# Performance work log

Measured on AMD Instinct MI355X. Metric: run time of the kernel, lower is better.

## Reference

```python
import jax, jax.numpy as jnp
from jax import lax
import numpy as np

D_MODEL = 1024
BATCH = 16
SEQ = 256
DEPTH = 1
DEC_BATCH = 8
DEC_SEQ = 1024

GRID_W = 64
CHUNK = 128
EPS = 1e-6
SSD_WIDTH = D_MODEL
SSD_HEAD_DIM = 64
SSD_HEADS = SSD_WIDTH // SSD_HEAD_DIM
SSD_GROUPS = 4
SSD_STATE = 128
CONV_K = 3
CONV_CH = SSD_WIDTH + 2 * SSD_GROUPS * SSD_STATE
RET_HEADS = 8
RET_QK_DIM = 64
RET_V_DIM = 128
RET_QK_WIDTH = RET_HEADS * RET_QK_DIM
RET_V_WIDTH = RET_HEADS * RET_V_DIM
MIX_WIDTH = SSD_WIDTH + RET_V_WIDTH
ROPE_BASE = 10000.0
IN_COLS = SSD_WIDTH + CONV_CH + 2 * SSD_HEADS + 2 * RET_QK_WIDTH + 2 * RET_V_WIDTH


def _rms(x, w):
    xf = x.astype(jnp.float32)
    y = xf * lax.rsqrt(jnp.mean(xf * xf, axis=-1, keepdims=True) + EPS)
    return (y * w).astype(x.dtype)


def _dwconv(x, w, b):
    y = lax.conv_general_dilated(x, w[:, None, :].astype(x.dtype), (1,),
                                 [(CONV_K // 2, CONV_K // 2)],
                                 dimension_numbers=('NWC', 'WIO', 'NWC'),
                                 feature_group_count=x.shape[-1])
    return y + b.astype(x.dtype)


def _grid_angles(L):
    rows = L // GRID_W
    row = jnp.repeat(jnp.arange(rows, dtype=jnp.float32), GRID_W)
    col = jnp.tile(jnp.arange(GRID_W, dtype=jnp.float32), rows)
    half = RET_QK_DIM // 2
    inv = ROPE_BASE ** (-jnp.arange(0, half, 2, dtype=jnp.float32) / half)
    return row[:, None] * inv, col[:, None] * inv


def _rot(x, ang):
    x1, x2 = jnp.split(x, 2, axis=-1)
    c = jnp.cos(ang)[None, :, None, :]
    s = jnp.sin(ang)[None, :, None, :]
    return jnp.concatenate([x1 * c - x2 * s, x2 * c + x1 * s], axis=-1)


def _grid_rope(x, angles):
    xr, xc = jnp.split(x, 2, axis=-1)
    return jnp.concatenate([_rot(xr, angles[0]), _rot(xc, angles[1])], axis=-1)


def _chunk_scan(q, k, v, log_a, s0):
    Bsz, L, H, _ = q.shape
    P = v.shape[-1]
    nc = L // CHUNK

    def to_chunks(t):
        return jnp.moveaxis(t.reshape((Bsz, nc, CHUNK) + t.shape[2:]), 1, 0)

    causal = jnp.tril(jnp.ones((CHUNK, CHUNK), dtype=bool))[None, :, :, None]

    def step(s, inp):
        qi, ki, vi, ai = inp
        cum = jnp.cumsum(ai, axis=1)
        seg = cum[:, :, None, :] - cum[:, None, :, :]
        decay = jnp.where(causal, jnp.exp(jnp.where(causal, seg, 0.0)), 0.0)
        scores = jnp.einsum('bihn,bjhn->bijh', qi, ki) * decay
        y = (jnp.einsum('bijh,bjhp->bihp', scores, vi)
             + jnp.einsum('bihn,bhnp->bihp', qi, s) * jnp.exp(cum)[..., None])
        tail = jnp.exp(cum[:, -1:, :] - cum)
        s_new = (s * jnp.exp(cum[:, -1, :])[:, :, None, None]
                 + jnp.einsum('bjhn,bjhp,bjh->bhnp', ki, vi, tail))
        return s_new, y

    s_fin, ys = lax.scan(step, s0, (to_chunks(q), to_chunks(k), to_chunks(v), to_chunks(log_a)))
    y = jnp.moveaxis(ys, 0, 1).reshape(Bsz, L, H, P)
    return y, s_fin


def _bidir(q, k_f, k_b, v, la_f, la_b, s0_f, s0_b):
    y_f, s_f = _chunk_scan(q, k_f, v, la_f, s0_f)
    fl = lambda t: jnp.flip(t, axis=1)
    y_b, s_b = _chunk_scan(fl(q), fl(k_b), fl(v), fl(la_b), s0_b)
    return y_f + fl(y_b), s_f, s_b


def _mixer(h, s0_ssd, s0_ret, angles, w_in, conv_w, conv_b, A_log, dt_bias, D_skip,
           ssd_norm_w, ret_decay, ret_norm_w, w_out):
    f32 = jnp.float32
    Bsz, L, _ = h.shape
    u = h @ w_in
    sizes = [SSD_WIDTH, CONV_CH, 2 * SSD_HEADS, RET_QK_WIDTH, RET_QK_WIDTH, RET_V_WIDTH]
    z, xbc, dt_raw, q, k, v, g = jnp.split(u, [int(i) for i in np.cumsum(sizes)], axis=-1)

    xbc = jax.nn.silu(_dwconv(xbc, conv_w, conv_b))
    gn = SSD_GROUPS * SSD_STATE
    xs, Bm, Cm = jnp.split(xbc, [SSD_WIDTH, SSD_WIDTH + gn], axis=-1)
    xs = xs.reshape(Bsz, L, SSD_HEADS, SSD_HEAD_DIM).astype(f32)
    rep = SSD_HEADS // SSD_GROUPS
    Bm = jnp.repeat(Bm.reshape(Bsz, L, SSD_GROUPS, SSD_STATE).astype(f32), rep, axis=2)
    Cm = jnp.repeat(Cm.reshape(Bsz, L, SSD_GROUPS, SSD_STATE).astype(f32), rep, axis=2)
    dt = jax.nn.softplus(dt_raw.reshape(Bsz, L, 2, SSD_HEADS).astype(f32) + dt_bias.astype(f32))
    log_a = dt * (-jnp.exp(A_log.astype(f32)))
    k_dir = Bm[:, :, None] * dt[..., None]
    y_s, sf, sb = _bidir(Cm, k_dir[:, :, 0], k_dir[:, :, 1], xs, log_a[:, :, 0], log_a[:, :, 1],
                         s0_ssd[:, 0].astype(f32), s0_ssd[:, 1].astype(f32))
    y_s = (y_s + D_skip.astype(f32)[:, None] * xs).reshape(Bsz, L, SSD_WIDTH)
    y_s = _rms(y_s * jax.nn.silu(z.astype(f32)), ssd_norm_w)

    qr = q.reshape(Bsz, L, RET_HEADS, RET_QK_DIM).astype(f32)
    kr = k.reshape(Bsz, L, RET_HEADS, RET_QK_DIM).astype(f32) * (RET_QK_DIM ** -0.5)
    if angles is not None:
        qr = _grid_rope(qr, angles)
        kr = _grid_rope(kr, angles)
    vr = v.reshape(Bsz, L, RET_HEADS, RET_V_DIM).astype(f32)
    lam = -jnp.exp(ret_decay.astype(f32))
    la_f = jnp.broadcast_to(lam[0], (Bsz, L, RET_HEADS))
    la_b = jnp.broadcast_to(lam[1], (Bsz, L, RET_HEADS))
    y_r, rf, rb = _bidir(qr, kr, kr, vr, la_f, la_b,
                         s0_ret[:, 0].astype(f32), s0_ret[:, 1].astype(f32))
    mu = jnp.mean(y_r, axis=-1, keepdims=True)
    var = jnp.mean(jnp.square(y_r - mu), axis=-1, keepdims=True)
    y_r = ((y_r - mu) * lax.rsqrt(var + EPS)).reshape(Bsz, L, RET_V_WIDTH)
    y_r = y_r * ret_norm_w * jax.nn.silu(g.astype(f32))

    mix = jnp.concatenate([y_s, y_r], axis=-1).astype(h.dtype)
    out = mix @ w_out
    return out, jnp.stack([sf, sb], axis=1), jnp.stack([rf, rb], axis=1)


def _layer(x, cond, s0_ssd, s0_ret, angles, w_mod, b_mod, norm_pre_w, norm_post_w, w_in,
           conv_w, conv_b, A_log, dt_bias, D_skip, ssd_norm_w, ret_decay, ret_norm_w, w_out):
    mod = jax.nn.silu(cond) @ w_mod + b_mod
    shift, scale, gate = jnp.split(mod, 3, axis=-1)
    h = _rms(x, norm_pre_w) * (1 + scale[:, None, :]) + shift[:, None, :]
    out, s_ssd, s_ret = _mixer(h.astype(x.dtype), s0_ssd, s0_ret, angles, w_in, conv_w, conv_b,
                               A_log, dt_bias, D_skip, ssd_norm_w, ret_decay, ret_norm_w, w_out)
    y = x + gate[:, None, :] * _rms(out, norm_post_w)
    return y.astype(x.dtype), s_ssd, s_ret


def setup_inputs(seed: int = 0) -> dict:
    key = jax.random.key(seed)
    ks = jax.random.split(key, 20)
    f32 = jnp.float32
    nrm = lambda k, s: jax.random.normal(k, s, f32)
    dt = jnp.exp(jax.random.uniform(ks[12], (DEPTH, 2, SSD_HEADS), f32)
                 * (jnp.log(0.1) - jnp.log(0.001)) + jnp.log(0.001))
    gammas = 1.0 - 2.0 ** (-5.0 - jnp.arange(RET_HEADS, dtype=f32))
    ret_base = jnp.log(-jnp.log(gammas))
    return {
        'x_prompt': nrm(ks[0], (BATCH, SEQ, D_MODEL)),
        'x_sample': nrm(ks[1], (DEC_BATCH, DEC_SEQ, D_MODEL)),
        'state_ssd': 0.1 * nrm(ks[2], (DEC_BATCH, DEPTH, 2, SSD_HEADS, SSD_STATE, SSD_HEAD_DIM)),
        'state_ret': 0.1 * nrm(ks[3], (DEC_BATCH, DEPTH, 2, RET_HEADS, RET_QK_DIM, RET_V_DIM)),
        'c': nrm(ks[4], (DEC_BATCH, D_MODEL)),
        'c_ctx': nrm(ks[5], (D_MODEL,)),
        'w_mod': nrm(ks[6], (DEPTH, D_MODEL, 3 * D_MODEL)) * D_MODEL ** -0.5,
        'b_mod': 0.02 * nrm(ks[7], (DEPTH, 3 * D_MODEL)),
        'norm_pre_w': 1.0 + 0.02 * nrm(ks[8], (DEPTH, D_MODEL)),
        'norm_post_w': 1.0 + 0.02 * nrm(ks[9], (DEPTH, D_MODEL)),
        'w_in': nrm(ks[10], (DEPTH, D_MODEL, IN_COLS)) * D_MODEL ** -0.5,
        'conv_w': nrm(ks[11], (DEPTH, CONV_K, CONV_CH)) * CONV_K ** -0.5,
        'conv_b': 0.02 * nrm(ks[13], (DEPTH, CONV_CH)),
        'ssd_A_log': jnp.log(jax.random.uniform(ks[14], (DEPTH, 2, SSD_HEADS), f32, 1.0, 16.0)),
        'ssd_dt_bias': dt + jnp.log(-jnp.expm1(-dt)),
        'ssd_D': 1.0 + 0.02 * nrm(ks[15], (DEPTH, SSD_HEADS)),
        'ssd_norm_w': 1.0 + 0.02 * nrm(ks[16], (DEPTH, SSD_WIDTH)),
        'ret_decay': ret_base + 0.01 * nrm(ks[17], (DEPTH, 2, RET_HEADS)),
        'ret_norm_w': 1.0 + 0.02 * nrm(ks[18], (DEPTH, RET_V_WIDTH)),
        'w_out': nrm(ks[19], (DEPTH, MIX_WIDTH, D_MODEL)) * MIX_WIDTH ** -0.5,
    }


def reference(x_prompt, x_sample, state_ssd, state_ret, c, c_ctx, w_mod, b_mod, norm_pre_w,
              norm_post_w, w_in, conv_w, conv_b, ssd_A_log, ssd_dt_bias, ssd_D, ssd_norm_w,
              ret_decay, ret_norm_w, w_out):
    angles = _grid_angles(x_sample.shape[1])
    nb = x_prompt.shape[0]
    zeros_ssd = jnp.zeros((nb, 2, SSD_HEADS, SSD_STATE, SSD_HEAD_DIM), jnp.float32)
    zeros_ret = jnp.zeros((nb, 2, RET_HEADS, RET_QK_DIM, RET_V_DIM), jnp.float32)
    yp, ys = x_prompt, x_sample
    ssd_states, ret_states = [], []
    for l in range(DEPTH):
        p = (w_mod[l], b_mod[l], norm_pre_w[l], norm_post_w[l], w_in[l], conv_w[l], conv_b[l],
             ssd_A_log[l], ssd_dt_bias[l], ssd_D[l], ssd_norm_w[l], ret_decay[l], ret_norm_w[l],
             w_out[l])
        yp, s_ssd, s_ret = _layer(yp, c_ctx[None, :], zeros_ssd, zeros_ret, None, *p)
        ys, _, _ = _layer(ys, c, state_ssd[:, l], state_ret[:, l], angles, *p)
        ssd_states.append(s_ssd)
        ret_states.append(s_ret)
    new_state_ssd = jnp.stack(ssd_states, axis=1)
    new_state_ret = jnp.stack(ret_states, axis=1)
    return (yp, ys, new_state_ssd, new_state_ret)
```

## Files before the change

### kernel.hip

```cpp
#include <hip/hip_runtime.h>
#include <hip/hip_cooperative_groups.h>
#include <cstdio>
namespace cg = cooperative_groups;

typedef unsigned short u16;
typedef __bf16 bf16v2 __attribute__((ext_vector_type(2)));
typedef float f32v2 __attribute__((ext_vector_type(2)));
typedef short s16x4 __attribute__((ext_vector_type(4)));
using bf16x8 = __attribute__((ext_vector_type(8))) short;
using f32x16 = __attribute__((ext_vector_type(16))) float;
using u32x4 = __attribute__((ext_vector_type(4))) unsigned;
#define DI __device__ __forceinline__
#define MFMA32(a, b, c) __builtin_amdgcn_mfma_f32_32x32x16_bf16((a), (b), (c), 0, 0, 0)

constexpr int NTOK = 12288;
constexpr int NPR = 4096;
constexpr int DM = 1024;
constexpr int INC = 6176;
constexpr int UC = 6144;
#ifndef PROBE
#define PROBE 0
#endif
constexpr int THREADS = 512;
constexpr int SMEM_BYTES = 152 * 1024;
// ... 447 lines not shown
    u32x4 o[4];
#pragma unroll
    for (int i = 0; i < 4; ++i) {
      const unsigned pu[4] = {r[i][0], r[i][1], r[i][2], r[i][3]}, cu[4] = {r[i + 1][0], r[i + 1][1], r[i + 1][2], r[i + 1][3]},
                     nu[4] = {r[i + 2][0], r[i + 2][1], r[i + 2][2], r[i + 2][3]};
      unsigned ov[4];
#pragma unroll
      for (int e2 = 0; e2 < 4; ++e2) {
        const float v0 = w0[2 * e2] * lo_bf(pu[e2]) + w1[2 * e2] * lo_bf(cu[e2]) + w2[2 * e2] * lo_bf(nu[e2]) + bs[2 * e2];
        const float v1 = w0[2 * e2 + 1] * hi_bf(pu[e2]) + w1[2 * e2 + 1] * hi_bf(cu[e2]) + w2[2 * e2 + 1] * hi_bf(nu[e2]) + bs[2 * e2 + 1];
        ov[e2] = pack2(silu_f(v0), silu_f(v1));
      }
      o[i] = u32x4{ov[0], ov[1], ov[2], ov[3]};
    }
    __syncthreads();
#pragma unroll
    for (int i = 0; i < 4; ++i) *(u32x4*)(up + (ptrdiff_t)i * UC) = o[i];
  }
}

constexpr int SC_ARR = 143360;
constexpr int SC_ITEM = SC_ARR + 5632;
constexpr int SC_CW = SC_ARR + 6144;

template <int W>
DI void issue_rows(const u16* __restrict__ u, u32x4* r, const int ucol, const int tok0) {
  constexpr int PC = W / 8, RS = THREADS / PC, NI = 128 / RS;
  const int tid = otid();
  const int c8 = tid % PC, r0 = tid / PC;
  const u16* base = u + (size_t)(tok0 + r0) * UC + ucol + c8 * 8;
#pragma unroll
  for (int i = 0; i < NI; ++i) r[i] = *(const u32x4*)(base + (size_t)i * (RS * UC));
}
template <int W, bool WITHV, bool WITHW>
DI void finish_rows(const u32x4* r, u16* dst, u16* dstw, const int ld, const float* wgt) {
  constexpr int PC = W / 8, RS = THREADS / PC, NI = 128 / RS;
  const int tid = otid();
  const int c8 = tid % PC, r0 = tid / PC;
#pragma unroll
  for (int i = 0; i < NI; ++i) {
    const int row = r0 + RS * i;
    if (WITHV) *(u32x4*)(dst + row * ld + c8 * 8) = r[i];
    if (WITHW) {
      const float wg = wgt[row];
      const unsigned xu[4] = {r[i][0], r[i][1], r[i][2], r[i][3]};
      unsigned o[4];
#pragma unroll
      for (int e = 0; e < 4; ++e) o[e] = pack2(lo_bf(xu[e]) * wg, hi_bf(xu[e]) * wg);
      *(uint4*)(dstw + row * ld + c8 * 8) = make_uint4(o[0], o[1], o[2], o[3]);
    }
  }
}
DI void issue_qk(const u16* __restrict__ u, u32x4* r, const int ucol, const int tok0) {
  const int tid = otid();
  const int row = tid >> 2, pp = tid & 3;
  const int pa = (pp & 1) + (pp >> 1) * 4;
  const u16* up = u + (size_t)(tok0 + row) * UC + ucol;
  r[0] = *(const u32x4*)(up + pa * 8);
  r[1] = *(const u32x4*)(up + pa * 8 + 16);
}
DI void finish_qk(const u32x4* r, const float4* tb, u16* dst, const int ld, const bool rope, const float scale) {
  const int tid = otid();
  const int row = tid >> 2, pp = tid & 3;
  const int pa = (pp & 1) + (pp >> 1) * 4, pb = pa + 2;
  const unsigned au[4] = {r[0][0], r[0][1], r[0][2], r[0][3]}, bu[4] = {r[1][0], r[1][1], r[1][2], r[1][3]};
  const float tf[16] = {tb[0].x, tb[0].y, tb[0].z, tb[0].w, tb[1].x, tb[1].y, tb[1].z, tb[1].w,
                        tb[2].x, tb[2].y, tb[2].z, tb[2].w, tb[3].x, tb[3].y, tb[3].z, tb[3].w};
  float o1[8], o2[8];
#pragma unroll
  for (int e = 0; e < 8; ++e) {
    const float x1 = (e & 1) ? hi_bf(au[e >> 1]) : lo_bf(au[e >> 1]);
    const float x2 = (e & 1) ? hi_bf(bu[e >> 1]) : lo_bf(bu[e >> 1]);
    const float cs = rope ? tf[2 * e] : 1.f, sn = rope ? tf[2 * e + 1] : 0.f;
    o1[e] = (x1 * cs - x2 * sn) * scale;
    o2[e] = (x2 * cs + x1 * sn) * scale;
  }
  *(uint4*)(dst + row * ld + pa * 8) = make_uint4(pack2(o1[0], o1[1]), pack2(o1[2], o1[3]), pack2(o1[4], o1[5]), pack2(o1[6], o1[7]));
  *(uint4*)(dst + row * ld + pb * 8) = make_uint4(pack2(o2[0], o2[1]), pack2(o2[2], o2[3]), pack2(o2[4], o2[5]), pack2(o2[6], o2[7]));
}
template <int N, int P, bool SSD>
__device__ __forceinline__ void scan_item(const Params& p, char* smem, const int stream, const int b, const int hd, const int unit0, int* qctr, int* s_item) {
  constexpr int LQ = N + 8, LV = P + 8;
  constexpr int PT = P / 64, NKS = N / 16, NT = N / 32;
  constexpr int NQ = SSD ? 4 : 2;
  u16* Qs = (u16*)smem;
  u16* Ks = Qs + 128 * LQ;
  u16* Vs = Ks + 128 * LQ;
  u16* Vw = Vs + 128 * LV;
  u16* SfT = Vw + 128 * LV;
  u16* SbT = SfT + P * LQ;
  float* dtf = (float*)(smem + SC_ARR);
  float* dtb = dtf + 128;
  float* cumf = dtb + 128;
  float* cumb = cumf + 128;
  float* ecf = cumb + 128;
  float* ecb = ecf + 128;
  float* wgt = ecb + 128;
  float* fct = (float*)(smem + SC_CW);

  int tid_ = threadIdx.x;
  asm volatile("" : "+v"(tid_));
  const int tid = tid_, lane = tid & 63, w = __builtin_amdgcn_readfirstlane(tid >> 6), l31 = lane & 31, h = lane >> 5;
  const int strip = w & 3, half = w >> 2;
  const int ntile = w % NT, ptile = w / NT;
  const int q4 = (lane & 15) >> 2, p4 = lane & 3, blk = (lane >> 4) & 1;
  const int L = stream ? 1024 : 256, nc = L / 128;
  const int seqbase = stream ? NPR + b * 1024 : b * 256;
  char* wsb = p.ws;
  asm volatile("" : "+s"(wsb));
  const u16* u = (const u16*)(wsb + OFF_U);
  const float* dtraw = (const float*)(wsb + OFF_DT);
  u16* mix = (u16*)(wsb + OFF_MIX);
  float* ssq = (float*)(wsb + OFF_SSQ);
  uint2* dump = (uint2*)(wsb + OFF_DUMP);
  const float4* ropetab = (const float4*)(wsb + OFF_ROPE);

  float Dh = 0.f, lamf = 0.f, lamb = 0.f, bias_d = 0.f, A_d = 0.f;
  const int grp = hd >> 2;
  if (SSD) {
    Dh = p.ssd_D[hd];
    const int d = w & 1;
    bias_d = p.dt_bias[d * 16 + hd];
    A_d = expf(p.A_log[d * 16 + hd]);
  } else {
    lamf = -expf(p.ret_decay[hd]);
    lamb = -expf(p.ret_decay[8 + hd]);
  }

  u32x4 rq[NQ], rk[NQ], rx[4];
  uint2 rdump[4];
  float4 rt[4];
  float rd0 = 0.f, rd1 = 0.f;

  auto issue_loads = [&](const int c, const int sweep) {
    const int tok0 = seqbase + c * 128, t0 = c * 128;
    if (sweep) {
      const uint2* dp = dump + ((size_t)(unit0 + c) * 8 + w) * 256;
#pragma unroll
      for (int g = 0; g < 4; ++g) rdump[g] = dp[g * 64 + lane];
    }
    if (SSD) {
      if (sweep) issue_rows<128>(u, rq, 2560 + grp * 128, tok0);
      issue_rows<128>(u, rk, 2048 + grp * 128, tok0);
      issue_rows<64>(u, rx, 1024 + hd * 64, tok0);
      if (w < 2) {
        const int ol = otid() & 63;
        const int sj0 = (w & 1) ? 127 - 2 * ol : 2 * ol, sj1 = (w & 1) ? 126 - 2 * ol : 2 * ol + 1;
        rd0 = dtraw[(size_t)(tok0 + sj0) * 32 + w * 16 + hd];
        rd1 = dtraw[(size_t)(tok0 + sj1) * 32 + w * 16 + hd];
      }
    } else {
      if (sweep) issue_qk(u, rq, 3072 + hd * 64, tok0);
      issue_qk(u, rk, 3584 + hd * 64, tok0);
      issue_rows<128>(u, rx, 4096 + hd * 128, tok0);
      if (stream) {
        const int ot = otid();
        const int row = ot >> 2, pp = ot & 3;
        const float4* tp = ropetab + ((size_t)(t0 + row) * 32 + (pp >> 1) * 16 + (pp & 1) * 8) / 2;
#pragma unroll
        for (int i = 0; i < 4; ++i) rt[i] = tp[i];
      }
    }
  };

  auto finish_loads = [&](const int c, const int sweep) {
    if (SSD) {
      if (w < 2) {
        const int ol = otid() & 63;
        const int sj0 = (w & 1) ? 127 - 2 * ol : 2 * ol, sj1 = (w & 1) ? 126 - 2 * ol : 2 * ol + 1;
        const float raw0 = rd0 + bias_d, raw1 = rd1 + bias_d;
        const float dt0 = fmaxf(raw0, 0.f) + __logf(1.f + __expf(-fabsf(raw0)));
        const float dt1 = fmaxf(raw1, 0.f) + __logf(1.f + __expf(-fabsf(raw1)));
        const float la0 = -dt0 * A_d, la1 = -dt1 * A_d;
        float s = la0 + la1;
#pragma unroll
        for (int d = 1; d < 64; d <<= 1) {
          const float t = __shfl_up(s, d);
          if (lane >= d) s += t;
        }
        const float tot = __shfl(s, 63);
        const float c1 = s, c0 = s - la1;
        float* dta = w ? dtb : dtf;
        float* cua = w ? cumb : cumf;
        float* eca = w ? ecb : ecf;
        dta[sj0] = dt0; dta[sj1] = dt1;
        cua[sj0] = c0; cua[sj1] = c1;
        eca[sj0] = __expf(c0); eca[sj1] = __expf(c1);
        if (w == sweep) {
          wgt[sj0] = dt0 * __expf(tot - c0);
          wgt[sj1] = dt1 * __expf(tot - c1);
        }
      }
    } else {
      if (tid < 128) {
        const float cf = (float)(tid + 1) * lamf, cb = (float)(128 - tid) * lamb;
        dtf[tid] = 1.f; dtb[tid] = 1.f;
        cumf[tid] = cf; cumb[tid] = cb;
        ecf[tid] = __expf(cf); ecb[tid] = __expf(cb);
        wgt[tid] = sweep ? __expf((float)tid * lamb) : __expf((float)(127 - tid) * lamf);
      }
    }
    __syncthreads();
    if (sweep) {
      const int ot = otid();
      const int s = ot >> 7, j = ot & 127;
      float val = 0.f;
      if (j < s * 32) val = dtf[j] * __expf(cumf[s * 32 - 1] - cumf[j]);
      else if (j >= s * 32 + 32) val = dtb[j] * __expf(cumb[s * 32 + 32] - cumb[j]);
      fct[ot] = val;
    }
    if (SSD) {
      if (sweep) finish_rows<128, true, false>(rq, Qs, nullptr, LQ, nullptr);
      finish_rows<128, true, false>(rk, Ks, nullptr, LQ, nullptr);
      if (sweep) finish_rows<64, true, true>(rx, Vs, Vw, LV, wgt);
      else finish_rows<64, false, true>(rx, Vs, Vw, LV, wgt);
    } else {
      if (sweep) finish_qk(rq, rt, Qs, LQ, stream != 0, 1.f);
      finish_qk(rk, rt, Ks, LQ, stream != 0, 0.125f);
      if (sweep) finish_rows<128, true, true>(rx, Vs, Vw, LV, wgt);
      else finish_rows<128, false, true>(rx, Vs, Vw, LV, wgt);
    }
    if (sweep) {
#pragma unroll
      for (int g = 0; g < 4; ++g) *(uint2*)(SfT + (ptile * 32 + l31) * LQ + ntile * 32 + 8 * g + 4 * h) = rdump[g];
    }
    __syncthreads();
  };

  auto state_update = [&](f32x16& S, const float dec) {
#pragma unroll
    for (int r = 0; r < 16; ++r) S[r] *= dec;
    const u16* ka0 = Ks + (8 * h + q4) * LQ + ntile * 32 + 16 * blk + 4 * p4;
    const u16* vb0 = Vw + (8 * h + q4) * LV + ptile * 32 + 16 * blk + 4 * p4;
    s16x4 ta[8][2], tb[8][2];
#pragma unroll
    for (int ks = 0; ks < 8; ++ks) {
      ta[ks][0] = tr_read(ka0 + ks * 16 * LQ);
      ta[ks][1] = tr_read(ka0 + ks * 16 * LQ + 4 * LQ);
      tb[ks][0] = tr_read(vb0 + ks * 16 * LV);
      tb[ks][1] = tr_read(vb0 + ks * 16 * LV + 4 * LV);
    }
    __builtin_amdgcn_sched_barrier(0);
#pragma unroll
    for (int ks = 0; ks < 8; ++ks) S = MFMA32(cat8(ta[ks][0], ta[ks][1]), cat8(tb[ks][0], tb[ks][1]), S);
    __builtin_amdgcn_sched_barrier(0);
  };

  auto load_state = [&](f32x16& S, const int dir) {
    if (stream) {
      const float* sp = SSD ? p.state_ssd + ((size_t)((b * 2 + dir) * 16 + hd)) * 128 * 64
                            : p.state_ret + ((size_t)((b * 2 + dir) * 8 + hd)) * 64 * 128;
#pragma unroll
      for (int r = 0; r < 16; ++r) S[r] = sp[(ntile * 32 + crow(r, h)) * P + ptile * 32 + l31];
    } else {
#pragma unroll
      for (int r = 0; r < 16; ++r) S[r] = 0.f;
    }
  };
  auto store_state = [&](const f32x16& S, const int dir) {
    if (!stream) {
      float* op = SSD ? p.out + (size_t)NTOK * DM + ((size_t)((b * 2 + dir) * 16 + hd)) * 128 * 64
                      : p.out + (size_t)NTOK * DM + (size_t)16 * 2 * 16 * 128 * 64 + ((size_t)((b * 2 + dir) * 8 + hd)) * 64 * 128;
#pragma unroll
      for (int r = 0; r < 16; ++r) op[(ntile * 32 + crow(r, h)) * P + ptile * 32 + l31] = S[r];
    }
  };

  f32x16 S;
  issue_loads(0, 0);
  load_state(S, 0);
#pragma unroll 1
  for (int c = 0; c < nc; ++c) {
    finish_loads(c, 0);
    {
      uint2* dp = dump + ((size_t)(unit0 + c) * 8 + w) * 256;
#pragma unroll
      for (int g = 0; g < 4; ++g) dp[g * 64 + lane] = make_uint2(pack2(S[4 * g], S[4 * g + 1]), pack2(S[4 * g + 2], S[4 * g + 3]));
    }
    if (c + 1 < nc) issue_loads(c + 1, 0);
    else {
      issue_loads(nc - 1, 1);
#pragma unroll
      for (int g = 0; g < 4; ++g) rdump[g] = make_uint2(pack2(S[4 * g], S[4 * g + 1]), pack2(S[4 * g + 2], S[4 * g + 3]));
    }
    state_update(S, __expf(cumf[127]));
    __syncthreads();
  }
  store_state(S, 0);

  load_state(S, 1);
#pragma unroll
  for (int g = 0; g < 4; ++g)
    *(uint2*)(SbT + (ptile * 32 + l31) * LQ + ntile * 32 + 8 * g + 4 * h) =
        make_uint2(pack2(S[4 * g], S[4 * g + 1]), pack2(S[4 * g + 2], S[4 * g + 3]));
  int nextq = 0;
#pragma unroll 1
  for (int c = nc - 1; c >= 0; --c) {
    const int tok0 = seqbase + c * 128;
    finish_loads(c, 1);
    if (c == 0 && threadIdx.x == 0) nextq = atomicAdd(qctr, 1);
    if (c > 0) issue_loads(c - 1, 1);

    const u16* qrow = Qs + (strip * 32 + l31) * LQ + h * 8;
    f32x16 Y[PT];
#pragma unroll
    for (int pt = 0; pt < PT; ++pt) {
      const int prow = (half * PT + pt) * 32 + l31;
      bf16x8 fq[NKS], fs[NKS];
      {
#pragma unroll
        for (int ks = 0; ks < NKS; ++ks) {
          fq[ks] = *(const bf16x8*)(qrow + ks * 16);
          fs[ks] = *(const bf16x8*)(SfT + prow * LQ + ks * 16 + h * 8);
        }
        __builtin_amdgcn_sched_barrier(0);
        f32x16 a1;
#pragma unroll
        for (int r = 0; r < 16; ++r) a1[r] = 0.f;
#pragma unroll
        for (int ks = 0; ks < NKS; ++ks) a1 = MFMA32(fq[ks], fs[ks], a1);
        __builtin_amdgcn_sched_barrier(0);
#pragma unroll
        for (int ks = 0; ks < NKS; ++ks) fs[ks] = *(const bf16x8*)(SbT + prow * LQ + ks * 16 + h * 8);
#pragma unroll
        for (int g = 0; g < 4; ++g) {
          const float4 ef = *(const float4*)(ecf + strip * 32 + 8 * g + 4 * h);
          Y[pt][4 * g + 0] = ef.x * a1[4 * g + 0];
          Y[pt][4 * g + 1] = ef.y * a1[4 * g + 1];
          Y[pt][4 * g + 2] = ef.z * a1[4 * g + 2];
          Y[pt][4 * g + 3] = ef.w * a1[4 * g + 3];
        }
      }
      {
        __builtin_amdgcn_sched_barrier(0);
        f32x16 a2;
#pragma unroll
        for (int r = 0; r < 16; ++r) a2[r] = 0.f;
#pragma unroll
        for (int ks = 0; ks < NKS; ++ks) a2 = MFMA32(fq[ks], fs[ks], a2);
        __builtin_amdgcn_sched_barrier(0);
#pragma unroll
        for (int g = 0; g < 4; ++g) {
          const float4 eb = *(const float4*)(ecb + strip * 32 + 8 * g + 4 * h);
          Y[pt][4 * g + 0] += eb.x * a2[4 * g + 0];
          Y[pt][4 * g + 1] += eb.y * a2[4 * g + 1];
          Y[pt][4 * g + 2] += eb.z * a2[4 * g + 2];
          Y[pt][4 * g + 3] += eb.w * a2[4 * g + 3];
        }
      }
    }
    const int ii = strip * 32 + l31;
    const float cfi = cumf[ii], cbi = cumb[ii];

#pragma unroll 1
    for (int jt = 0; jt < 4; ++jt) {
      f32x16 G;
#pragma unroll
      for (int r = 0; r < 16; ++r) G[r] = 0.f;
      s16x4 tv[PT][4];
      {
        bf16x8 fk[NKS], fq[NKS];
#pragma unroll
        for (int ks = 0; ks < NKS; ++ks) {
          fk[ks] = *(const bf16x8*)(Ks + (jt * 32 + l31) * LQ + ks * 16 + h * 8);
          fq[ks] = *(const bf16x8*)(qrow + ks * 16);
        }
        __builtin_amdgcn_sched_barrier(0);
#pragma unroll
        for (int ks = 0; ks < NKS; ++ks) G = MFMA32(fk[ks], fq[ks], G);
        __builtin_amdgcn_sched_barrier(0);
#pragma unroll
        for (int pt = 0; pt < PT; ++pt) {
          const u16* vp = Vs + (jt * 32 + 4 * h + q4) * LV + (half * PT + pt) * 32 + 16 * blk + 4 * p4;
          tv[pt][0] = tr_read(vp);
          tv[pt][1] = tr_read(vp + 8 * LV);
          tv[pt][2] = tr_read(vp + 16 * LV);
          tv[pt][3] = tr_read(vp + 24 * LV);
        }
        __builtin_amdgcn_sched_barrier(0);
      }
      if (jt == strip) {
#pragma unroll
        for (int g = 0; g < 4; ++g) {
          const int jb = jt * 32 + 8 * g + 4 * h;
          const float4 cf4 = *(const float4*)(cumf + jb), cb4 = *(const float4*)(cumb + jb);
          const float4 df4 = *(const float4*)(dtf + jb), db4 = *(const float4*)(dtb + jb);
          const float cfa[4] = {cf4.x, cf4.y, cf4.z, cf4.w}, cba[4] = {cb4.x, cb4.y, cb4.z, cb4.w};
          const float dfa[4] = {df4.x, df4.y, df4.z, df4.w}, dba[4] = {db4.x, db4.y, db4.z, db4.w};
#pragma unroll
          for (int e = 0; e < 4; ++e) {
            const int j = jb + e;
            const float tf = __expf(cfi - cfa[e]) * dfa[e];
            const float tb = __expf(cbi - cba[e]) * dba[e];
            const float m = ((ii >= j) ? tf : 0.f) + ((ii <= j) ? tb : 0.f);
            float pv = G[4 * g + e] * m;
            if (SSD && ii == j) pv += Dh;
            G[4 * g + e] = pv;
          }
        }
      } else {
        const float ei = (jt < strip) ? __expf(cfi - cumf[strip * 32 - 1]) : __expf(cbi - cumb[strip * 32 + 32]);
#pragma unroll
        for (int g = 0; g < 4; ++g) {
          const float4 f4 = *(const float4*)(fct + strip * 128 + jt * 32 + 8 * g + 4 * h);
          G[4 * g + 0] *= ei * f4.x;
          G[4 * g + 1] *= ei * f4.y;
          G[4 * g + 2] *= ei * f4.z;
          G[4 * g + 3] *= ei * f4.w;
        }
      }
      const bf16x8 pf0 = pack8(G[0], G[1], G[2], G[3], G[4], G[5], G[6], G[7]);
      const bf16x8 pf1 = pack8(G[8], G[9], G[10], G[11], G[12], G[13], G[14], G[15]);
#pragma unroll
      for (int pt = 0; pt < PT; ++pt) {
        Y[pt] = MFMA32(pf0, cat8(tv[pt][0], tv[pt][1]), Y[pt]);
        Y[pt] = MFMA32(pf1, cat8(tv[pt][2], tv[pt][3]), Y[pt]);
      }
    }
    state_update(S, __expf(cumb[0]));
    constexpr int CPR = P / 8, NIT = 128 * CPR / THREADS;
    const int ec8 = tid % CPR, er0 = tid / CPR;
    const int ecol = SSD ? hd * 64 + ec8 * 8 : hd * 128 + ec8 * 8;
    uint4 gz[NIT];
#pragma unroll
    for (int i = 0; i < NIT; ++i)
      gz[i] = *(const uint4*)(u + (size_t)(tok0 + er0 + i * (THREADS / CPR)) * UC + (SSD ? 0 : 5120) + ecol);
    const float* nwp = SSD ? p.ssd_norm_w + ecol : p.ret_norm_w + ecol;
    const float4 n0 = *(const float4*)nwp, n1 = *(const float4*)(nwp + 4);
    const float nw[8] = {n0.x, n0.y, n0.z, n0.w, n1.x, n1.y, n1.z, n1.w};
    __syncthreads();
#pragma unroll
    for (int g = 0; g < 4; ++g)
      *(uint2*)(SbT + (ptile * 32 + l31) * LQ + ntile * 32 + 8 * g + 4 * h) =
          make_uint2(pack2(S[4 * g], S[4 * g + 1]), pack2(S[4 * g + 2], S[4 * g + 3]));
    constexpr int LY = P + 4;
    float* Yst = (float*)smem;
#pragma unroll
    for (int pt = 0; pt < PT; ++pt)
#pragma unroll
      for (int r = 0; r < 16; ++r) Yst[(strip * 32 + crow(r, h)) * LY + (half * PT + pt) * 32 + l31] = Y[pt][r];
    __syncthreads();
#pragma unroll
    for (int i = 0; i < NIT; ++i) {
      const int row = er0 + i * (THREADS / CPR);
      const float* yp = Yst + row * LY + ec8 * 8;
      const float4 y0 = *(const float4*)yp, y1 = *(const float4*)(yp + 4);
      float v[8] = {y0.x, y0.y, y0.z, y0.w, y1.x, y1.y, y1.z, y1.w};
      const size_t tok = (size_t)(tok0 + row);
      const unsigned zu[4] = {gz[i].x, gz[i].y, gz[i].z, gz[i].w};
      if (SSD) {
        float sq = 0.f;
#pragma unroll
        for (int e = 0; e < 8; ++e) {
          const float z = (e & 1) ? hi_bf(zu[e >> 1]) : lo_bf(zu[e >> 1]);
          v[e] *= silu_f(z);
          sq += v[e] * v[e];
        }
        sq += __shfl_xor(sq, 1);
        sq += __shfl_xor(sq, 2);
        sq += __shfl_xor(sq, 4);
        if (ec8 == 0) ssq[tok * 16 + hd] = sq;
        *(uint4*)(mix + tok * 2048 + ecol) = make_uint4(pack2(v[0] * nw[0], v[1] * nw[1]), pack2(v[2] * nw[2], v[3] * nw[3]),
                                                        pack2(v[4] * nw[4], v[5] * nw[5]), pack2(v[6] * nw[6], v[7] * nw[7]));
      } else {
        float s = 0.f;
#pragma unroll
        for (int e = 0; e < 8; ++e) s += v[e];
        s += __shfl_xor(s, 1);
        s += __shfl_xor(s, 2);
        s += __shfl_xor(s, 4);
        s += __shfl_xor(s, 8);
        const float mean = s * (1.f / 128.f);
        float s2 = 0.f;
#pragma unroll
        for (int e = 0; e < 8; ++e) {
          v[e] -= mean;
          s2 += v[e] * v[e];
        }
        s2 += __shfl_xor(s2, 1);
        s2 += __shfl_xor(s2, 2);
        s2 += __shfl_xor(s2, 4);
        s2 += __shfl_xor(s2, 8);
        const float rstd = rsqrtf(s2 * (1.f / 128.f) + 1e-6f);
#pragma unroll
        for (int e = 0; e < 8; ++e) {
          const float gv = (e & 1) ? hi_bf(zu[e >> 1]) : lo_bf(zu[e >> 1]);
          v[e] = v[e] * rstd * nw[e] * silu_f(gv);
        }
        *(uint4*)(mix + tok * 2048 + 1024 + ecol) =
            make_uint4(pack2(v[0], v[1]), pack2(v[2], v[3]), pack2(v[4], v[5]), pack2(v[6], v[7]));
      }
    }
  }
  store_state(S, 1);
  if (threadIdx.x == 0) *s_item = nextq;
}

__device__ __forceinline__ void phase3(const Params& p, char* smem, const int ctr_idx) {
  int* s_item = (int*)(smem + SC_ITEM);
  int* ctr = (int*)(p.ws + OFF_CTR) + ctr_idx;
  if (threadIdx.x == 0) *s_item = atomicAdd(ctr, 1);
  __syncthreads();
#pragma unroll 1
  for (;;) {
    const int q = *s_item;
    __syncthreads();
    if (q >= 576) break;
    int kind, stream, bb, hd, unit0;
    if (q < 128) { kind = 0; stream = 1; bb = q >> 4; hd = q & 15; unit0 = q * 8; }
    else if (q < 192) { kind = 1; stream = 1; bb = (q - 128) >> 3; hd = (q - 128) & 7; unit0 = 1024 + (q - 128) * 8; }
    else if (q < 448) { kind = 0; stream = 0; bb = (q - 192) >> 4; hd = (q - 192) & 15; unit0 = 1536 + (q - 192) * 2; }
    else { kind = 1; stream = 0; bb = (q - 448) >> 3; hd = (q - 448) & 7; unit0 = 2048 + (q - 448) * 2; }
    if (kind == 0) scan_item<128, 64, true>(p, smem, stream, bb, hd, unit0, ctr, s_item);
    else scan_item<64, 128, false>(p, smem, stream, bb, hd, unit0, ctr, s_item);
    __syncthreads();
  }
}

__device__ __forceinline__ void phase5(const Params& p) {
  const int tid = otid(), lane = tid & 63, w = tid >> 6;
  const float* mod = (const float*)(p.ws + OFF_MOD);
  const float* ob = (const float*)(p.ws + OFF_OUTB);
  const float* ssq2 = (const float*)(p.ws + OFF_SSQ2);
  for (int row = blockIdx.x * 8 + w; row < NTOK; row += gridDim.x * 8) {
    const float* xr = (row < NPR) ? p.x_prompt + (size_t)row * DM : p.x_sample + (size_t)(row - NPR) * DM;
    const int mr = (row < NPR) ? 0 : 1 + ((row - NPR) >> 10);
    float s = (lane < 16) ? ssq2[(size_t)row * 16 + lane] : 0.f;
#pragma unroll
    for (int m = 8; m >= 1; m >>= 1) s += __shfl_xor(s, m);
    s = __shfl(s, 0);
    const float rstd = rsqrtf(s * (1.f / 1024.f) + 1e-6f);
#pragma unroll
    for (int i = 0; i < 4; ++i) {
      const int k = (i * 64 + lane) * 4;
      const float4 xv = *(const float4*)(xr + k);
      const float4 ov = *(const float4*)(ob + (size_t)row * DM + k);
      const float4 nw = *(const float4*)(p.norm_post_w + k);
      const float4 gt = *(const float4*)(mod + mr * 3072 + 2048 + k);
      float4 y;
      y.x = xv.x + gt.x * ov.x * rstd * nw.x;
      y.y = xv.y + gt.y * ov.y * rstd * nw.y;
      y.z = xv.z + gt.z * ov.z * rstd * nw.z;
      y.w = xv.w + gt.w * ov.w * rstd * nw.w;
      *(float4*)(p.out + (size_t)row * DM + k) = y;
    }
  }
}

__global__ void __launch_bounds__(THREADS) fwd_megakernel(Params p) {
  extern __shared__ __attribute__((aligned(16))) char smem[];
  cg::grid_group grid = cg::this_grid();
  const int G = gridDim.x;
  const int bx = blockIdx.x;
  const int rb = (G % 8 == 0) ? (bx % 8) * (G / 8) + bx / 8 : bx;

  unsigned* gbar = (unsigned*)(p.ws + OFF_CTR + 1024);
  unsigned epoch = 0u;
  if (p.ws == nullptr) grid.sync();
  phase0(p, smem);
#if PROBE == 5
  phase0(p, smem);
  grid_barrier(gbar, epoch);
#endif
#if PROBE == 4
  for (int i = 0; i < 10; ++i) grid_barrier(gbar, epoch);
#endif
  phase1(p);
  grid_barrier(gbar, epoch);
#if PROBE == 6
  phase1(p);
  grid_barrier(gbar, epoch);
#endif
  {
    u32x4 sra[4], srb[4];
    bool have0 = false;
    for (int id = rb; id < 48 * 25; id += G) {
      const int band = id / 200, rem = id % 200;
      const int id2 = id + G;
      const bool has2 = id2 < 48 * 25;
      const int band2 = id2 / 200, rem2 = id2 % 200;
      gemm_tile<0, 4>(p, (const u16*)(p.ws + OFF_H), (const u16*)(p.ws + OFF_WTIN), 1024, band * 8 + (rem & 7), rem >> 3, smem, sra, srb,
                      have0, has2, band2 * 8 + (rem2 & 7), rem2 >> 3);
      have0 = has2;
    }
  }
  {
    const int nfull = (48 * 25) % G;
    const int nhelp = (nfull > 0) ? G - nfull : G;
    const int hb = (nfull > 0) ? rb - nfull : rb;
    if (hb >= 0)
      for (int q = hb; q < 512; q += nhelp)
        p0_transpose_item(p.w_out, 1024, (u16*)(p.ws + OFF_WTOUT), 2048, q / 16, q % 16, 1024, false, smem);
  }
  grid_barrier(gbar, epoch);
#if PROBE == 1
  for (int id = rb; id < 48 * 25; id += G) {
    const int band = id / 200, rem = id % 200;
    u32x4 sra[4], srb[4];
    gemm_tile<0, 4>(p, (const u16*)(p.ws + OFF_H), (const u16*)(p.ws + OFF_WTIN), 1024, band * 8 + (rem & 7), rem >> 3, smem, sra, srb, false, false, 0, 0);
  }
  grid_barrier(gbar, epoch);
#endif
  phase_conv(p);
  grid_barrier(gbar, epoch);
  phase3(p, smem, 0);
#if PROBE == 2
  phase3(p, smem, 1);
#endif
  grid_barrier(gbar, epoch);
#if PROBE == 3
  for (int id = rb; id < 64 * 4; id += G)
  {
    u32x4 sra[3], srb[4];
    gemm_tile<1, 3>(p, (const u16*)(p.ws + OFF_MIX), (const u16*)(p.ws + OFF_WTOUT), 2048, id >> 2, id & 3, smem, sra, srb, false, false, 0, 0);
  }
  grid_barrier(gbar, epoch);
#endif
  for (int id = rb; id < 64 * 4; id += G)
  {
    u32x4 sra[3], srb[4];
    gemm_tile<1, 3>(p, (const u16*)(p.ws + OFF_MIX), (const u16*)(p.ws + OFF_WTOUT), 2048, id >> 2, id & 3, smem, sra, srb, false, false, 0, 0);
  }
  grid_barrier(gbar, epoch);
  phase5(p);
#if PROBE == 7
  phase5(p);
#endif
}

extern "C" void kernel_launch(void* const* d_in, const int* in_sizes, int n_in, void* d_out, int out_size, void* d_ws,
                              size_t ws_size, hipStream_t stream) {
  static int grid_blocks = 0;
  if (!grid_blocks) {
    int dev = 0, cus = 0, per_cu = 0;
    hipGetDevice(&dev);
    hipDeviceGetAttribute(&cus, hipDeviceAttributeMultiprocessorCount, dev);
    hipFuncSetAttribute((const void*)fwd_megakernel, hipFuncAttributeMaxDynamicSharedMemorySize, SMEM_BYTES);
    hipOccupancyMaxActiveBlocksPerMultiprocessor(&per_cu, fwd_megakernel, THREADS, SMEM_BYTES);
    if (per_cu < 1) per_cu = 1;
    grid_blocks = cus * per_cu;
  }
  Params p{};
  const float* const* in = (const float* const*)d_in;
  p.x_prompt = in[0]; p.x_sample = in[1]; p.state_ssd = in[2]; p.state_ret = in[3]; p.c = in[4]; p.c_ctx = in[5];
  p.w_mod = in[6]; p.b_mod = in[7]; p.norm_pre_w = in[8]; p.norm_post_w = in[9]; p.w_in = in[10]; p.conv_w = in[11];
  p.conv_b = in[12]; p.A_log = in[13]; p.dt_bias = in[14]; p.ssd_D = in[15]; p.ssd_norm_w = in[16]; p.ret_decay = in[17];
  p.ret_norm_w = in[18]; p.w_out = in[19];
  p.out = (float*)d_out;
  p.ws = (char*)d_ws;
  hipMemsetAsync((char*)d_ws + OFF_CTR, 0, 8192, stream);
  void* args[] = {&p};
  hipError_t e = hipLaunchCooperativeKernel((void*)fwd_megakernel, dim3(grid_blocks), dim3(THREADS), args, SMEM_BYTES, stream);
  if (e != hipSuccess) fprintf(stderr, "cooperative launch failed: %s (grid %d)\n", hipGetErrorString(e), grid_blocks);
}
```

Measured before the change: 538.3 us.

## Split SSD chunk work by direction across wave halves instead of by output columns

For the SSD path (P=64, where each half previously took one 32-column tile), each half now covers all output columns but handles only one direction: half 0 does the forward state contribution and the lower/diagonal key tiles, half 1 does the backward state and the upper key tiles. The two partial Y results go to separate shared-memory regions and are summed in the epilogue. This roughly halves the per-wave G-matrix (K·Q) MFMA and decay-scaling work, which was duplicated across halves, at the cost of a larger Y staging area in shared memory and an extra read-and-add in the epilogue.

```diff
diff --git a/kernel.hip b/kernel.hip
--- a/kernel.hip
+++ b/kernel.hip
@@ -773,7 +773,38 @@
     if (c > 0) issue_loads(c - 1, 1);
 
     const u16* qrow = Qs + (strip * 32 + l31) * LQ + h * 8;
-    f32x16 Y[PT];
+    constexpr bool SJ = SSD;
+    constexpr int YT = SJ ? 2 : PT;
+    f32x16 Y[YT];
+    if constexpr (SJ) {
+      const u16* Sx = half ? SbT : SfT;
+      const float* ex = half ? ecb : ecf;
+#pragma unroll
+      for (int pt = 0; pt < 2; ++pt) {
+        const int prow = pt * 32 + l31;
+        bf16x8 fq[NKS], fs[NKS];
+#pragma unroll
+        for (int ks = 0; ks < NKS; ++ks) {
+          fq[ks] = *(const bf16x8*)(qrow + ks * 16);
+          fs[ks] = *(const bf16x8*)(Sx + prow * LQ + ks * 16 + h * 8);
+        }
+        __builtin_amdgcn_sched_barrier(0);
+        f32x16 a1;
+#pragma unroll
+        for (int r = 0; r < 16; ++r) a1[r] = 0.f;
+#pragma unroll
+        for (int ks = 0; ks < NKS; ++ks) a1 = MFMA32(fq[ks], fs[ks], a1);
+        __builtin_amdgcn_sched_barrier(0);
+#pragma unroll
+        for (int g = 0; g < 4; ++g) {
+          const float4 ef = *(const float4*)(ex + strip * 32 + 8 * g + 4 * h);
+          Y[pt][4 * g + 0] = ef.x * a1[4 * g + 0];
+          Y[pt][4 * g + 1] = ef.y * a1[4 * g + 1];
+          Y[pt][4 * g + 2] = ef.z * a1[4 * g + 2];
+          Y[pt][4 * g + 3] = ef.w * a1[4 * g + 3];
+        }
+      }
+    } else {
 #pragma unroll
     for (int pt = 0; pt < PT; ++pt) {
       const int prow = (half * PT + pt) * 32 + l31;
@@ -820,15 +851,17 @@
         }
       }
     }
+    }
     const int ii = strip * 32 + l31;
     const float cfi = cumf[ii], cbi = cumb[ii];
 
 #pragma unroll 1
-    for (int jt = 0; jt < 4; ++jt) {
+    for (int jj = 0; jj < (SJ ? 2 : 4); ++jj) {
+      const int jt = SJ ? half * 2 + jj : jj;
       f32x16 G;
 #pragma unroll
       for (int r = 0; r < 16; ++r) G[r] = 0.f;
-      s16x4 tv[PT][4];
+      s16x4 tv[YT][4];
       {
         bf16x8 fk[NKS], fq[NKS];
 #pragma unroll
@@ -841,8 +874,8 @@
         for (int ks = 0; ks < NKS; ++ks) G = MFMA32(fk[ks], fq[ks], G);
         __builtin_amdgcn_sched_barrier(0);
 #pragma unroll
-        for (int pt = 0; pt < PT; ++pt) {
-          const u16* vp = Vs + (jt * 32 + 4 * h + q4) * LV + (half * PT + pt) * 32 + 16 * blk + 4 * p4;
+        for (int pt = 0; pt < YT; ++pt) {
+          const u16* vp = Vs + (jt * 32 + 4 * h + q4) * LV + (SJ ? pt : half * PT + pt) * 32 + 16 * blk + 4 * p4;
           tv[pt][0] = tr_read(vp);
           tv[pt][1] = tr_read(vp + 8 * LV);
           tv[pt][2] = tr_read(vp + 16 * LV);
@@ -883,7 +916,7 @@
       const bf16x8 pf0 = pack8(G[0], G[1], G[2], G[3], G[4], G[5], G[6], G[7]);
       const bf16x8 pf1 = pack8(G[8], G[9], G[10], G[11], G[12], G[13], G[14], G[15]);
 #pragma unroll
-      for (int pt = 0; pt < PT; ++pt) {
+      for (int pt = 0; pt < YT; ++pt) {
         Y[pt] = MFMA32(pf0, cat8(tv[pt][0], tv[pt][1]), Y[pt]);
         Y[pt] = MFMA32(pf1, cat8(tv[pt][2], tv[pt][3]), Y[pt]);
       }
@@ -907,9 +940,10 @@
     constexpr int LY = P + 4;
     float* Yst = (float*)smem;
 #pragma unroll
-    for (int pt = 0; pt < PT; ++pt)
-#pragma unroll
-      for (int r = 0; r < 16; ++r) Yst[(strip * 32 + crow(r, h)) * LY + (half * PT + pt) * 32 + l31] = Y[pt][r];
+    for (int pt = 0; pt < YT; ++pt)
+#pragma unroll
+      for (int r = 0; r < 16; ++r)
+        Yst[(SJ ? half * (128 * LY) : 0) + (strip * 32 + crow(r, h)) * LY + (SJ ? pt : half * PT + pt) * 32 + l31] = Y[pt][r];
     __syncthreads();
 #pragma unroll
     for (int i = 0; i < NIT; ++i) {
@@ -917,6 +951,11 @@
       const float* yp = Yst + row * LY + ec8 * 8;
       const float4 y0 = *(const float4*)yp, y1 = *(const float4*)(yp + 4);
       float v[8] = {y0.x, y0.y, y0.z, y0.w, y1.x, y1.y, y1.z, y1.w};
+      if constexpr (SJ) {
+        const float4 z0 = *(const float4*)(yp + 128 * LY), z1 = *(const float4*)(yp + 128 * LY + 4);
+        v[0] += z0.x; v[1] += z0.y; v[2] += z0.z; v[3] += z0.w;
+        v[4] += z1.x; v[5] += z1.y; v[6] += z1.z; v[7] += z1.w;
+      }
       const size_t tok = (size_t)(tok0 + row);
       const unsigned zu[4] = {gz[i].x, gz[i].y, gz[i].z, gz[i].w};
       if (SSD) {
```

Result: no change. 535.5 us (-0.5%).
